# Kernel optimization log

Measured on AMD Instinct MI355X. Metric: run time of the kernel, lower is better.

## Reference

```python
import jax, jax.numpy as jnp
from jax import lax

D_MODEL = 1024
BATCH = 2
SEQ = 8192
DEPTH = 4
DEC_BATCH = 32
DEC_SEQ = 1
PAST_LEN = 8192

HEAD_DIM = 64
N_ATT_HEADS = D_MODEL // (2 * HEAD_DIM)
N_RWKV_HEADS = D_MODEL // HEAD_DIM - N_ATT_HEADS
ATT_W = N_ATT_HEADS * HEAD_DIM
RWKV_W = N_RWKV_HEADS * HEAD_DIM
LORA_DECAY = 64
LORA_ICLR = 64
LORA_GATE = 128
LORA_VRES = 32
ATT_COLS = 3 * ATT_W
RWKV_COLS = 3 * RWKV_W + LORA_DECAY + LORA_ICLR + LORA_GATE
DILATED_PATTERNS = ((128, 1), (512, 4), (2048, 16))
WINDOW_MAX = max(w for w, _ in DILATED_PATTERNS)
BAND_BLOCK = 128
ROPE_THETA = 10000.0
D_FF = 4 * D_MODEL
DEEPNORM_ALPHA = (2.0 * DEPTH) ** 0.25
DEEPNORM_BETA = (8.0 * DEPTH) ** -0.25
LN_EPS = 1e-5
GN_EPS = 64e-5
RMS_EPS = 1e-6
F32 = jnp.float32


def layer_norm(x, g, b):
    xf = x.astype(F32)
    mu = xf.mean(-1, keepdims=True)
    var = jnp.square(xf - mu).mean(-1, keepdims=True)
    return ((xf - mu) * lax.rsqrt(var + LN_EPS) * g.astype(F32) + b.astype(F32)).astype(x.dtype)


def rope(x, pos):
    half = HEAD_DIM // 2
    inv = ROPE_THETA ** (-jnp.arange(half, dtype=F32) * (2.0 / HEAD_DIM))
    ang = pos.astype(F32)[:, None] * inv[None, :]
    cos = jnp.cos(ang)[None, :, None, :]
    sin = jnp.sin(ang)[None, :, None, :]
    xf = x.astype(F32)
    x1, x2 = xf[..., :half], xf[..., half:]
    return jnp.concatenate([x1 * cos - x2 * sin, x1 * sin + x2 * cos], -1).astype(x.dtype)


def combine_dilations(outs, lses):
    wts = jax.nn.softmax(jnp.stack(lses, 0), axis=0)
    return jnp.einsum('pbth,pbthd->bthd', wts, jnp.stack(outs, 0))


def dilated_band_attention(q, k, v, dilation, n_back):
    B, T, H, Dh = q.shape
    span = dilation * BAND_BLOCK
    Tp = -(-T // span) * span
    M = Tp // dilation
    nb = M // BAND_BLOCK

    def to_blocks(a):
        a = jnp.pad(a, ((0, 0), (0, Tp - T), (0, 0), (0, 0)))
        a = a.reshape(B, M, dilation, H, Dh).transpose(0, 2, 1, 3, 4)
        return a.reshape(B, dilation, nb, BAND_BLOCK, H, Dh)

    def with_prev(a):
        prev = jnp.pad(a[:, :, :-1], ((0, 0), (0, 0), (1, 0), (0, 0), (0, 0), (0, 0)))
        return jnp.concatenate([prev, a], axis=3)

    qb = to_blocks(q)
    kb = with_prev(to_blocks(k))
    vb = with_prev(to_blocks(v))
    s = jnp.einsum('brnqhd,brnkhd->brnhqk', qb, kb, preferred_element_type=F32) * (HEAD_DIM ** -0.5)
    qi = jnp.arange(BAND_BLOCK)
    ki = jnp.arange(2 * BAND_BLOCK) - BAND_BLOCK
    dist = qi[:, None] - ki[None, :]
    key_m = jnp.arange(nb)[:, None] * BAND_BLOCK + ki[None, :]
    valid = ((dist >= 0) & (dist <= n_back))[None] & (key_m >= 0)[:, None, :]
    s = jnp.where(valid[None, None, :, None], s, -jnp.inf)
    mx = s.max(-1, keepdims=True)
    e = jnp.exp(s - mx)
    den = e.sum(-1, keepdims=True)
    o = jnp.einsum('brnhqk,brnkhd->brnhqd', e, vb.astype(F32)) / den
    lse = (mx + jnp.log(den))[..., 0]
    o = o.transpose(0, 1, 2, 4, 3, 5).reshape(B, dilation, M, H, Dh)
    o = o.transpose(0, 2, 1, 3, 4).reshape(B, Tp, H, Dh)[:, :T]
    lse = lse.transpose(0, 1, 2, 4, 3).reshape(B, dilation, M, H)
    lse = lse.transpose(0, 2, 1, 3).reshape(B, Tp, H)[:, :T]
    return o, lse


def dilated_attention_prompt(q, k, v):
    outs, lses = [], []
    for window, dilation in DILATED_PATTERNS:
        o, l = dilated_band_attention(q, k, v, dilation, window // dilation)
        outs.append(o)
        lses.append(l)
    return combine_dilations(outs, lses)


def dilated_attention_decode(q, k_new, v_new, k_buf, v_buf):
    L = k_buf.shape[1]
    S = q.shape[1]
    k_ext = jnp.concatenate([k_buf.astype(k_new.dtype), k_new], axis=1)
    v_ext = jnp.concatenate([v_buf.astype(v_new.dtype), v_new], axis=1)
    outs, lses = [], []
    for window, dilation in DILATED_PATTERNS:
        offs = jnp.arange(window // dilation + 1) * dilation
        idx = L + jnp.arange(S)[:, None] - offs[None, :]
        valid = idx >= 0
        idx = jnp.maximum(idx, 0)
        kg = jnp.take(k_ext, idx, axis=1)
        vg = jnp.take(v_ext, idx, axis=1)
        s = jnp.einsum('bshd,bsjhd->bshj', q, kg, preferred_element_type=F32) * (HEAD_DIM ** -0.5)
        s = jnp.where(valid[None, :, None, :], s, -jnp.inf)
        mx = s.max(-1, keepdims=True)
        e = jnp.exp(s - mx)
        den = e.sum(-1, keepdims=True)
        outs.append(jnp.einsum('bshj,bsjhd->bshd', e, vg.astype(F32)) / den)
        lses.append((mx + jnp.log(den))[..., 0])
    return combine_dilations(outs, lses)


def token_shift(p, p_prev0, mu):
    prev = jnp.concatenate([p_prev0[:, None], p[:, :-1]], axis=1)
    return p + (prev - p) * mu


def rwkv7_time_mix(z, v_first, wkv0, lp):
    B, T, _ = z.shape
    H, N = N_RWKV_HEADS, HEAD_DIM
    z = z.astype(F32)
    r = z[..., :RWKV_W]
    k = z[..., RWKV_W:2 * RWKV_W]
    v = z[..., 2 * RWKV_W:3 * RWKV_W]
    o = 3 * RWKV_W
    w_lo = z[..., o:o + LORA_DECAY]
    o += LORA_DECAY
    a_lo = z[..., o:o + LORA_ICLR]
    o += LORA_ICLR
    g_lo = z[..., o:o + LORA_GATE]
    w = -jax.nn.softplus(-(lp['decay_base'].astype(F32) + jnp.tanh(w_lo) @ lp['decay_up'].astype(F32))) - 0.5
    decay = jnp.exp(-jnp.exp(w))
    a = jax.nn.sigmoid(lp['iclr_base'].astype(F32) + a_lo @ lp['iclr_up'].astype(F32))
    g = jax.nn.sigmoid(g_lo) @ lp['gate_up'].astype(F32)
    if v_first is None:
        v_first = v
    else:
        vres_lo = z[..., RWKV_COLS:]
        v = v + (v_first - v) * jax.nn.sigmoid(lp['vres_base'].astype(F32) + vres_lo @ lp['vres_up'].astype(F32))
    kk = (k * lp['key_scale_k'].astype(F32)).reshape(B, T, H, N)
    kk = kk / jnp.maximum(jnp.sqrt(jnp.sum(kk * kk, -1, keepdims=True)), 1e-12)
    k = k * (1.0 + (a - 1.0) * lp['key_scale_a'].astype(F32))
    rh, kh, vh = (t.reshape(B, T, H, N) for t in (r, k, v))
    dh, ah = decay.reshape(B, T, H, N), a.reshape(B, T, H, N)

    def step(S, inp):
        r_t, w_t, k_t, v_t, a_t, b_t = inp
        sa = jnp.einsum('bhvk,bhk->bhv', S, a_t)
        S = S * w_t[:, :, None, :] + sa[..., None] * b_t[:, :, None, :] + v_t[..., None] * k_t[:, :, None, :]
        return S, jnp.einsum('bhvk,bhk->bhv', S, r_t)

    xs = tuple(jnp.moveaxis(t, 1, 0) for t in (rh, dh, kh, vh, -kk, kk * ah))
    S_T, y = lax.scan(step, wkv0.astype(F32), xs)
    y = jnp.moveaxis(y, 0, 1)
    mu = y.mean(-1, keepdims=True)
    var = jnp.square(y - mu).mean(-1, keepdims=True)
    y = ((y - mu) * lax.rsqrt(var + GN_EPS)).reshape(B, T, RWKV_W)
    y = y * lp['gn_g'].astype(F32) + lp['gn_b'].astype(F32)
    bonus = jnp.sum(rh * kh * lp['bonus_rk'].astype(F32).reshape(H, N), -1, keepdims=True) * vh
    y = (y + bonus.reshape(B, T, RWKV_W)) * g
    return y, v_first, S_T


def hybrid_layer(x, pos, x_prev, wkv0, kv_buf, v_first, lp):
    B, T, _ = x.shape
    w_comb = lp['w_in']
    p = x @ w_comb
    q = p[..., :ATT_W].reshape(B, T, N_ATT_HEADS, HEAD_DIM)
    k = p[..., ATT_W:2 * ATT_W].reshape(B, T, N_ATT_HEADS, HEAD_DIM)
    v = p[..., 2 * ATT_W:ATT_COLS].reshape(B, T, N_ATT_HEADS, HEAD_DIM)
    q, k = rope(q, pos), rope(k, pos)
    if kv_buf is None:
        att = dilated_attention_prompt(q, k, v)
    else:
        att = dilated_attention_decode(q, k, v, kv_buf[0], kv_buf[1])
    att = att.reshape(B, T, ATT_W)
    att = att * lax.rsqrt(jnp.mean(jnp.square(att), -1, keepdims=True) + RMS_EPS) * lp['att_gain'].astype(F32)
    pr = p[..., ATT_COLS:]
    if x_prev is None:
        prev0 = jnp.zeros((B, pr.shape[-1]), pr.dtype)
    else:
        prev0 = x_prev.astype(x.dtype) @ w_comb[:, ATT_COLS:]
    z = token_shift(pr, prev0, lp['shift_mu'])
    rw, v_first, S_T = rwkv7_time_mix(z, v_first, wkv0, lp)
    mix = jnp.concatenate([att.astype(x.dtype), rw.astype(x.dtype)], -1) @ lp['w_out']
    x1 = layer_norm(DEEPNORM_ALPHA * x + mix, lp['ln1_g'], lp['ln1_b'])
    h = jnp.square(jax.nn.relu(x1 @ lp['w_ff_up'])) @ lp['w_ff_down']
    y = layer_norm(DEEPNORM_ALPHA * x1 + h, lp['ln2_g'], lp['ln2_b'])
    return y, x[:, -1], S_T, k, v, v_first


def setup_inputs(seed: int = 0) -> dict:
    key = jax.random.key(seed)
    ks = iter(jax.random.split(key, 40))

    def nrm(shape, scale):
        return jax.random.normal(next(ks), shape, F32) * scale

    def unif(shape, lo, hi):
        return jax.random.uniform(next(ks), shape, F32, lo, hi)

    kv_len = min(WINDOW_MAX, PAST_LEN)
    p_main = ATT_COLS + RWKV_COLS
    return {
        "x_prompt": nrm((BATCH, SEQ, D_MODEL), 1.0),
        "x_sample": nrm((DEC_BATCH, DEC_SEQ, D_MODEL), 1.0),
        "state_shift": nrm((DEPTH, DEC_BATCH, D_MODEL), 1.0),
        "state_wkv": nrm((DEPTH, DEC_BATCH, N_RWKV_HEADS, HEAD_DIM, HEAD_DIM), 0.5),
        "cache_k": nrm((DEPTH, DEC_BATCH, kv_len, N_ATT_HEADS, HEAD_DIM), 1.0),
        "cache_v": nrm((DEPTH, DEC_BATCH, kv_len, N_ATT_HEADS, HEAD_DIM), 1.0),
        "w_in": nrm((DEPTH, D_MODEL, p_main), D_MODEL ** -0.5),
        "w_vres_in": nrm((DEPTH - 1, D_MODEL, LORA_VRES), D_MODEL ** -0.5),
        "shift_mu": unif((DEPTH, RWKV_COLS), 0.1, 0.9),
        "vres_mu": unif((DEPTH - 1, LORA_VRES), 0.1, 0.9),
        "decay_base": unif((DEPTH, RWKV_W), -6.0, 0.0),
        "decay_up": nrm((DEPTH, LORA_DECAY, RWKV_W), 0.05),
        "iclr_base": nrm((DEPTH, RWKV_W), 0.2),
        "iclr_up": nrm((DEPTH, LORA_ICLR, RWKV_W), 0.5 * LORA_ICLR ** -0.5),
        "gate_up": nrm((DEPTH, LORA_GATE, RWKV_W), LORA_GATE ** -0.5),
        "vres_base": 1.0 + nrm((DEPTH - 1, RWKV_W), 0.1),
        "vres_up": nrm((DEPTH - 1, LORA_VRES, RWKV_W), 0.1),
        "key_scale_k": 0.85 + nrm((DEPTH, RWKV_W), 0.05),
        "key_scale_a": 1.0 + nrm((DEPTH, RWKV_W), 0.05),
        "bonus_rk": nrm((DEPTH, RWKV_W), 0.1),
        "gn_g": 1.0 + nrm((DEPTH, RWKV_W), 0.05),
        "gn_b": nrm((DEPTH, RWKV_W), 0.02),
        "att_gain": 1.0 + nrm((DEPTH, ATT_W), 0.05),
        "w_out": nrm((DEPTH, D_MODEL, D_MODEL), DEEPNORM_BETA * D_MODEL ** -0.5),
        "ln1_g": 1.0 + nrm((DEPTH, D_MODEL), 0.05),
        "ln1_b": nrm((DEPTH, D_MODEL), 0.02),
        "w_ff_up": nrm((DEPTH, D_MODEL, D_FF), D_MODEL ** -0.5),
        "w_ff_down": nrm((DEPTH, D_FF, D_MODEL), DEEPNORM_BETA * D_FF ** -0.5),
        "ln2_g": 1.0 + nrm((DEPTH, D_MODEL), 0.05),
        "ln2_b": nrm((DEPTH, D_MODEL), 0.02),
    }
# ... rest of the reference not shown
```

## Files before the change

### kernel.hip

```cpp
#include <hip/hip_runtime.h>
#include <cstdio>
#include <cstdint>
#include <cmath>
namespace pg8 {
#define PG8_LAS __attribute__((address_space(3)))
typedef unsigned short bf16_t;
typedef short bf16x8 __attribute__((ext_vector_type(8)));
typedef float f32x4 __attribute__((ext_vector_type(4)));
typedef unsigned u32x4 __attribute__((ext_vector_type(4)));
constexpr int BM = 256, BK = 64, HALF = 128, HTB = HALF * BK * 2  , STAGE_BYTES = 8 * HTB, NXCD = 8, WGM = 8;

__host__ __device__ __forceinline__ int lds_byte(int r, int c) { const int st = (r >> 4) * 2 + (c >> 5), rr = r & 15, cc = c & 31, ob = rr * 64 + cc * 2; return st * 1024 + (ob ^ (((ob >> 9) & 1) << 5)); }
__host__ __device__ __forceinline__ void stage_rc(int b, int& R, int& C) { const int st = b / 1024, sb = b % 1024, swz = sb ^ (((sb >> 9) & 1) << 5); R = (st >> 1) * 16 + swz / 64; C = (st & 1) * 32 + (swz % 64) / 2; }
__host__ __device__ __forceinline__ int perm32(int rho) { const int n = rho >> 4, i = rho & 15; return 8 * (i >> 2) + 4 * n + (i & 3); }

struct Unit { int pm, pn; };
struct Gemm { const bf16_t* A; const bf16_t* Bt; int M, N, K; };

struct StaticOrder {
    int nM, nN, nwg, G, c;
    __host__ __device__ void init(int M, int N, int G_, int c_) { nM = M / BM; nN = N / BM; nwg = nM * nN; G = G_; c = c_; }
    __host__ __device__ bool next(int i, Unit& u) const {
        const long L = (long)i * G + c; if (L >= nwg) return false;
        int wgid = (int)L; { const int q = nwg / NXCD, r = nwg % NXCD, xcd = wgid % NXCD, off = wgid / NXCD; wgid = (xcd < r ? xcd * (q + 1) : r * (q + 1) + (xcd - r) * q) + off; }
// ... 444 lines not shown
        unsigned nloc = b.st[0], nx = b.st[1];
        if (nloc == 0u) { xcd_barrier_complete(bar, b.x, nloc, nx); b.st[0] = nloc; b.st[1] = nx; }
        const unsigned old = xb_add(&bar[XB_XSUB(b.x)], 1u);
        const unsigned gen = old / nloc;
        if (old + 1u == (gen + 1u) * nloc) {
            __builtin_amdgcn_fence(__ATOMIC_RELEASE, "agent");
            asm volatile("s_waitcnt vmcnt(0)" ::: "memory");
            const unsigned og = xb_add(&bar[XB_TOP], 1u);
            const unsigned tg = og / nx;
            if (og + 1u == (tg + 1u) * nx) xb_add(&bar[XB_TOPGEN], 1u);
            else XB_SPIN(xb_ld(&bar[XB_TOPGEN]) == tg, bar);
            __builtin_amdgcn_fence(__ATOMIC_ACQUIRE, "agent");
            xb_add(&bar[XB_XGEN(b.x)], 1u);
            asm volatile("s_waitcnt vmcnt(0)" ::: "memory");
        } else {
            XB_SPIN(xb_ld(&bar[XB_XGEN(b.x)]) == gen, bar);
            __builtin_amdgcn_fence(__ATOMIC_ACQUIRE, "agent");
            asm volatile("s_waitcnt vmcnt(0)" ::: "memory");
        }
    }
    __syncthreads();
}
struct Args { const float* in[30]; float* out; unsigned char* ws; };
struct Frame {
    unsigned char* lds;
    volatile LAS unsigned* MISC;
    gu32* ctl;
    int tid, lane, wave, vcu, G, gw, NGW;
    const float* const* in; float* out; unsigned char* ws;
};
template <bool SWAP>
DI void p0_transpose_item(const float* W, int ldw, int K, int csrc0, bf16* WT, int row_off, const float* gsc, LAS float* scr, int kb, int nb, int lane, float* csum = nullptr, int ncs = 0, const float* bsh = nullptr) {
    const int k0 = 64 * kb, n0 = 32 * nb;
    float s1 = 0.f, s2 = 0.f;
    float wv[32], gk = 1.f, bk = 0.f;
#pragma unroll
    for (int i = 0; i < 32; ++i) wv[i] = W[(size_t)(k0 + 2 * i + (lane >> 5)) * ldw + csrc0 + n0 + (lane & 31)];
    if (gsc) gk = gsc[k0 + lane]; if (bsh) bk = bsh[k0 + lane];
#pragma unroll
    for (int i = 0; i < 32; ++i) { const int kk = 2 * i + (lane >> 5); float v = wv[i]; s2 += v * __shfl(bk, kk); v *= __shfl(gk, kk); s1 += rbf(v); scr[kk * 33 + (lane & 31)] = v; }
    if (csum) { s1 += __shfl_xor(s1, 32); s2 += __shfl_xor(s2, 32); if (lane < 32) { int dr = n0 + lane; if (SWAP) dr = orig2lgcl(dr); csum[(size_t)(kb * 2 + 0) * ncs + row_off + dr] = s1; csum[(size_t)(kb * 2 + 1) * ncs + row_off + dr] = s2; } }
    LDS_WAIT(); asm volatile("" ::: "memory");
    const int c = lane & 7;
#pragma unroll
    for (int j = 0; j < 4; ++j) { const int n = (lane >> 3) + 8 * j; const LAS float* s = scr + (8 * c) * 33 + n;
        v4u o; o.x = pk2(s[0 * 33], s[1 * 33]); o.y = pk2(s[2 * 33], s[3 * 33]); o.z = pk2(s[4 * 33], s[5 * 33]); o.w = pk2(s[6 * 33], s[7 * 33]);
        int dr = n0 + n; if (SWAP) dr = orig2lgcl(dr);
        *(v4u*)(WT + (size_t)(row_off + dr) * K + k0 + 8 * c) = o; }
    LDS_WAIT(); asm volatile("" ::: "memory");
}
DI void p0_prologue(Frame& F) {
    LAS float* scr = (LAS float*)((LAS unsigned char*)F.lds + F.wave * 16384);
    const float* const* in = F.in; unsigned char* ws = F.ws;
    constexpr int I_IN = 16 * 104, I_VR = 16, I_INU = 16 * 56, I_OUT = 16 * 32, I_UP = 16 * 128, I_DN = 64 * 32;
    constexpr int I_L = I_IN + I_VR + I_INU + I_VR + I_OUT + I_UP + I_DN;
    for (int it = F.gw; it < DEPTH * I_L; it += F.NGW) {
        const int l = it / I_L; int r = it % I_L;
        const float* g2p = l > 0 ? in[28] + (size_t)(l - 1) * DM : nullptr;
        bf16* win = (bf16*)(ws + WS_WIN) + (size_t)l * NIN * DM; bf16* winu = (bf16*)(ws + WS_WINU) + (size_t)l * NRWU * DM;
        if (r < I_IN) { const int kb = r / 104, nb = r % 104; const float* W = in[6] + (size_t)l * DM * 3328;
            float* cs = l > 0 ? (float*)(ws + WS_CSUM) + (size_t)l * 32 * NIN : nullptr; const float* b2p = l > 0 ? in[29] + (size_t)(l - 1) * DM : nullptr;
            if (nb < 32) p0_transpose_item<true>(W, 3328, DM, 0, win, 0, g2p, scr, kb, nb, F.lane, cs, NIN, b2p); else p0_transpose_item<false>(W, 3328, DM, 0, win, 0, g2p, scr, kb, nb, F.lane, cs, NIN, b2p); continue; } r -= I_IN;
        if (r < I_VR) { if (l > 0) p0_transpose_item<false>(in[7] + (size_t)(l - 1) * DM * 32, 32, DM, 0, win, 3328, g2p, scr, r, 0, F.lane, (float*)(ws + WS_CSUM) + (size_t)l * 32 * NIN, NIN, in[29] + (size_t)(l - 1) * DM); continue; } r -= I_VR;
        if (r < I_INU) { const int kb = r / 56, nb = r % 56; p0_transpose_item<false>(in[6] + (size_t)l * DM * 3328, 3328, DM, RW0, winu, 0, nullptr, scr, kb, nb, F.lane); continue; } r -= I_INU;
        if (r < I_VR) { if (l > 0) p0_transpose_item<false>(in[7] + (size_t)(l - 1) * DM * 32, 32, DM, 0, winu, 1792, nullptr, scr, r, 0, F.lane); continue; } r -= I_VR;
        if (r < I_OUT) { p0_transpose_item<false>(in[23] + (size_t)l * DM * DM, DM, DM, 0, (bf16*)(ws + WS_WOUT) + (size_t)l * DM * DM, 0, nullptr, scr, r / 32, r % 32, F.lane); continue; } r -= I_OUT;
        if (r < I_UP) { p0_transpose_item<false>(in[26] + (size_t)l * DM * FFD, FFD, DM, 0, (bf16*)(ws + WS_WUP) + (size_t)l * FFD * DM, 0, in[24] + (size_t)l * DM, scr, r / 128, r % 128, F.lane, (float*)(ws + WS_CSUP) + (size_t)l * 32 * FFD, FFD, in[25] + (size_t)l * DM); continue; } r -= I_UP;
        p0_transpose_item<false>(in[27] + (size_t)l * FFD * DM, DM, FFD, 0, (bf16*)(ws + WS_WDN) + (size_t)l * DM * FFD, 0, nullptr, scr, r / 32, r % 32, F.lane);
    }
    for (int m0 = F.gw; m0 < M; m0 += 4 * F.NGW) { f32x4 v[4][4];
#pragma unroll
        for (int q = 0; q < 4; ++q) { const f32x4* xr = (const f32x4*)(in[0] + (size_t)(m0 + q * F.NGW) * DM) + F.lane;
#pragma unroll
            for (int j = 0; j < 4; ++j) v[q][j] = xr[64 * j]; }
// ... 455 lines not shown
        { const size_t sb_ = ((size_t)seq * NSEG + gp) * 4096;
#pragma unroll
          for (int mb = 0; mb < 4; ++mb) qc[mb] = *(const f32x4*)(QSEG + sb_ + (size_t)(16 * rb + fr) * 64 + 16 * mb + 4 * fq); }
        if (gp + 1 < g) P2_LOAD(pn, gp + 1);
        bf16x8 bh[2], bl[2]; split_hl(S[0], S[1], bh[0], bl[0]); split_hl(S[2], S[3], bh[1], bl[1]);
#pragma unroll
        for (int mb = 0; mb < 4; ++mb) { f32x4 acc = {0.f, 0.f, 0.f, 0.f};
#pragma unroll
            for (int ks = 0; ks < 2; ++ks) { bf16x8 ah, al; split_hl(pc[mb][ks][0], pc[mb][ks][1], ah, al);
                acc = mfma16(ah, bh[ks], acc); acc = mfma16(al, bh[ks], acc); acc = mfma16(ah, bl[ks], acc); }
            S[mb] = acc + qc[mb]; }
#pragma unroll
        for (int mb = 0; mb < 4; ++mb) {
#pragma unroll
            for (int ks = 0; ks < 2; ++ks) { pc[mb][ks][0] = pn[mb][ks][0]; pc[mb][ks][1] = pn[mb][ks][1]; } }
    }
#undef P2_LOAD
    float* yp = P.YPRE + ((size_t)b * TSEQ + (size_t)g * SEGCH * 16 + 4 * fq) * 512 + h * 64 + 16 * rb + fr;
    chain_run<2>(S, P, seq * NCH + g * SEGCH, SEGCH, rb, yp, lane);
    if (g == NSEG - 1) {
#pragma unroll
        for (int mb = 0; mb < 4; ++mb) *(f32x4*)(wkv_out + (size_t)(16 * rb + fr) * 64 + 16 * mb + 4 * fq) = S[mb];
    }
}
constexpr int GC_GUP = 0, GC_F = 64 * 272, GC_BYTES = 64 * 272 + 256 * 4;
DI void gate_cache_fill(const RwkvP& P, int h, LAS unsigned char* gc, int tid) {
#pragma unroll
    for (int q = 0; q < 2; ++q) { const int idx = tid + 512 * q, row = idx >> 4, ch = idx & 15;
        *(LAS v4u*)(gc + GC_GUP + row * 272 + ch * 16) = *(const v4u*)(P.gupT + (size_t)(h * 64 + row) * 128 + ch * 8); }
    LAS float* f = (LAS float*)(gc + GC_F);
    if (tid < 64) { f[tid] = P.gng[h * 64 + tid]; f[64 + tid] = P.gnb[h * 64 + tid]; }
    if (tid >= 64 && tid < 192) f[128 + tid - 64] = P.mu[1664 + tid - 64];
}
DI void rwkv_b3_unit(const RwkvP& P, int unit, const LAS unsigned char* gc, int lane) {
    asm volatile("" : "+v"(lane));
    const int fr = lane & 15, fq = lane >> 4;
    const int seq = unit >> 9, c = unit & 511, b = seq >> 3, h = seq & 7;
    const size_t row = (size_t)b * TSEQ + 16 * c + fr;
    const bool hasprev = (c | fr) != 0;
    const bf16* crp = P.PR + row * PRP; const bf16* prp = hasprev ? crp - PRP : P.ZROW;
    const f32x4 z4 = {0.f, 0.f, 0.f, 0.f};
    const LAS float* gf = (const LAS float*)(gc + GC_F);
    bf16x8 sg[4];
#pragma unroll
    for (int ks = 0; ks < 4; ++ks) { float z[8]; lerp8(crp, prp, 1664 + 8 * fq + 32 * ks, gf + 128 + 8 * fq + 32 * ks, z);
        sg[ks] = pk8(fsigmoid(z[0]), fsigmoid(z[1]), fsigmoid(z[2]), fsigmoid(z[3]), fsigmoid(z[4]), fsigmoid(z[5]), fsigmoid(z[6]), fsigmoid(z[7])); }
    f32x4 g[4], y[4]; float s = 0.f;
#pragma unroll
    for (int mb = 0; mb < 4; ++mb) { f32x4 a = z4;
#pragma unroll
        for (int ks = 0; ks < 4; ++ks) a = mfma16(*(const LAS bf16x8*)(gc + GC_GUP + (16 * mb + fr) * 272 + 16 * fq + 64 * ks), sg[ks], a);
        g[mb] = a;
        y[mb] = *(const f32x4*)(P.YPRE + row * 512 + h * 64 + 16 * mb + 4 * fq); s += (y[mb][0] + y[mb][1]) + (y[mb][2] + y[mb][3]); }
    s += __shfl_xor(s, 16); s += __shfl_xor(s, 32);
    const float mean = s * (1.f / 64.f); float q = 0.f;
#pragma unroll
    for (int mb = 0; mb < 4; ++mb) { y[mb] = y[mb] - mean; q += (y[mb][0] * y[mb][0] + y[mb][1] * y[mb][1]) + (y[mb][2] * y[mb][2] + y[mb][3] * y[mb][3]); }
    q += __shfl_xor(q, 16); q += __shfl_xor(q, 32);
    const float rstd = 1.0f / sqrtf(q * (1.f / 64.f) + GN_EPS);
    const float bon = P.BON[row * 8 + h];
#pragma unroll
    for (int mb = 0; mb < 4; ++mb) { const int cl = 16 * mb + 4 * fq, ch = h * 64 + cl;
        const f32x4 gg = *(const LAS f32x4*)(gf + cl), gb = *(const LAS f32x4*)(gf + 64 + cl); const v2u vw = *(const v2u*)(P.VV + row * 512 + ch);
        const f32x4 v = {bflo(vw.x), bfhi(vw.x), bflo(vw.y), bfhi(vw.y)};
        const f32x4 o = (y[mb] * rstd * gg + gb + v * bon) * g[mb];
        v2u w; w.x = pk2(o[0], o[1]); w.y = pk2(o[2], o[3]); *(v2u*)(P.MIX + row * 1024 + 512 + ch) = w; }
}
DI f32x16 dec_gemm(const bf16* A, const bf16* Wt, int K, LAS float* red  , int wave, int lane) {
    const int r = lane & 31, h = lane >> 5, kw = K >> 3;
    const bf16* ap = A + (size_t)r * K + wave * kw + 8 * h; const bf16* bp = Wt + (size_t)r * K + wave * kw + 8 * h;
    f32x16 acc; for (int i = 0; i < 16; ++i) acc[i] = 0.f;
#pragma unroll 16
    for (int k = 0; k < kw; k += 16) acc = mfma32(ld8(ap + k), ld8(bp + k), acc);
    __syncthreads();
#pragma unroll
    for (int i = 0; i < 16; ++i) red[(wave * 16 + i) * 64 + lane] = acc[i];
    __syncthreads();
    if (wave == 0) {
#pragma unroll
        for (int i = 0; i < 16; ++i) { float s = 0.f;
#pragma unroll
            for (int w = 0; w < 8; ++w) s += red[(w * 16 + i) * 64 + lane];
            asm volatile("" : "+v"(s) :: "memory"); acc[i] = s; } }
    return acc;
}
DI void dec_row_stats(const float* st, LAS float* sc, int lane) {
    if (lane < 32) { float s = 0.f, q = 0.f; const f32x4* p = (const f32x4*)(st + (size_t)lane * 64);
#pragma unroll
        for (int i = 0; i < 16; ++i) { const f32x4 v = p[i]; s += v[0] + v[2]; q += v[1] + v[3]; if ((i & 3) == 3) asm volatile("" : "+v"(s), "+v"(q) :: "memory"); }
        const float mu = s * (1.f / 1024.f), var = fmaxf(q * (1.f / 1024.f) - mu * mu, 0.f); sc[2 * lane] = mu; sc[2 * lane + 1] = 1.0f / sqrtf(var + LN_EPS); }
    LDS_WAIT();
}
struct DecP {
    unsigned char* dec; int l;
    const float* xs;
    const float *c1in, *c2in, *c1up, *c2up, *g1, *b1, *g2p, *b2p;
    const bf16 *win, *winu, *wout, *wup, *wdn;
    float* out;
};
// ... 78 lines not shown
    for (int e = 0; e < 4; ++e) { o4[e] += __shfl_xor(o4[e], 16); o4[e] += __shfl_xor(o4[e], 32); }
    const float p0 = fexp(s0 - mg); den += p0; o4 = (o4 + vn * p0) * (1.0f / den); mx = mg;
    if (g == 0) *(f32x4*)((float*)(D.dec + DEC_OP) + ((size_t)p * MD + bd) * 512 + h * 64 + 4 * dq) = o4;
    if (lane == 0) ((float*)(D.dec + DEC_LSE))[((size_t)p * MD + bd) * 8 + h] = mx + __logf(den);
}
DI void dec_rwkv_task(const DecP& D, const float* const* in, int bd, int h, LAS float* sv  , int lane) {
    const int l = D.l, ch = h * 64 + lane;
    const float* PD = (const float*)(D.dec + DEC_PD) + (size_t)bd * NIN + RW0; const float* PS = (const float*)(D.dec + DEC_PS) + (size_t)bd * NRWU;
    const float* mu = in[8] + (size_t)l * 1792;
    auto zf = [&](int col) { const float pr = PD[col], pv = PS[col]; return pr + (pv - pr) * mu[col]; };
    const float zr = zf(ch), zk = zf(512 + ch), zv0 = zf(1024 + ch);
    float vl = 0.f; if (l > 0 && lane < 32) { const float pr = PD[1792 + lane], pv = PS[1792 + lane]; vl = pr + (pv - pr) * in[9][(size_t)(l - 1) * 32 + lane]; }
    sv[lane] = ftanh(zf(1536 + lane)); sv[64 + lane] = zf(1600 + lane); sv[128 + lane] = fsigmoid(zf(1664 + lane)); sv[192 + lane] = fsigmoid(zf(1728 + lane)); sv[256 + lane] = vl;
    LDS_WAIT();
    float dw = 0.f, da = 0.f, dv = 0.f, gt = 0.f;
    const float* du = in[11] + (size_t)l * 64 * 512 + ch; const float* iu = in[13] + (size_t)l * 64 * 512 + ch; const float* gu = in[14] + (size_t)l * 128 * 512 + ch;
#pragma unroll 2
    for (int m4 = 0; m4 < 16; ++m4) { const f32x4 a = *(const LAS f32x4*)(sv + 4 * m4), b = *(const LAS f32x4*)(sv + 64 + 4 * m4), c = *(const LAS f32x4*)(sv + 128 + 4 * m4), d = *(const LAS f32x4*)(sv + 192 + 4 * m4);
#pragma unroll
        for (int e = 0; e < 4; ++e) { const int m = 4 * m4 + e; dw += a[e] * du[(size_t)m * 512]; da += b[e] * iu[(size_t)m * 512]; gt += c[e] * gu[(size_t)m * 512] + d[e] * gu[(size_t)(64 + m) * 512]; } }
    if (l > 0) { const float* vu = in[16] + (size_t)(l - 1) * 32 * 512 + ch;
#pragma unroll
        for (int m4 = 0; m4 < 8; ++m4) { const f32x4 a = *(const LAS f32x4*)(sv + 256 + 4 * m4);
#pragma unroll
            for (int e = 0; e < 4; ++e) dv += a[e] * vu[(size_t)(4 * m4 + e) * 512]; } }
    const float w = -fsoftplus(-(in[10][(size_t)l * 512 + ch] + dw)) - 0.5f, decay = fexp(-fexp(w));
    const float a = fsigmoid(in[12][(size_t)l * 512 + ch] + da);
    float* VFD = (float*)(D.dec + DEC_VF) + (size_t)bd * 512 + ch;
    float v = zv0; if (l == 0) *VFD = zv0; else v = zv0 + (*VFD - zv0) * fsigmoid(in[15][(size_t)(l - 1) * 512 + ch] + dv);
    const float kr = zk * in[17][(size_t)l * 512 + ch]; const float kn = kr / fmaxf(sqrtf(wave_sum(kr * kr)), 1e-12f);
    const float k2 = zk * (1.f + (a - 1.f) * in[18][(size_t)l * 512 + ch]);
    const float bon = wave_sum(zr * k2 * in[19][(size_t)l * 512 + ch]);
    LDS_WAIT();
    sv[320 + lane] = -kn; sv[384 + lane] = decay; sv[448 + lane] = kn * a; sv[512 + lane] = k2; sv[576 + lane] = zr;
    LDS_WAIT();
    const float* S0 = in[3] + ((((size_t)l * MD + bd) * NH + h) * 64 + lane) * 64;
    float* So = D.out + O_WKS + ((((size_t)l * MD + bd) * NH + h) * 64 + lane) * 64;
    float sa = 0.f;
    { f32x4 Sr[16];
#pragma unroll
      for (int q = 0; q < 16; ++q) Sr[q] = *(const f32x4*)(S0 + 4 * q);
#pragma unroll
      for (int q = 0; q < 16; ++q) { const f32x4 a4 = *(const LAS f32x4*)(sv + 320 + 4 * q); sa += (Sr[q][0] * a4[0] + Sr[q][1] * a4[1]) + (Sr[q][2] * a4[2] + Sr[q][3] * a4[3]); } }
    asm volatile("" ::: "memory");
    float y = 0.f;
#pragma unroll 8
    for (int q = 0; q < 16; ++q) { const f32x4 s0 = *(const f32x4*)(S0 + 4 * q); const f32x4 w4 = *(const LAS f32x4*)(sv + 384 + 4 * q), b4 = *(const LAS f32x4*)(sv + 448 + 4 * q), k4 = *(const LAS f32x4*)(sv + 512 + 4 * q), r4 = *(const LAS f32x4*)(sv + 576 + 4 * q);
        const f32x4 s4 = s0 * w4 + b4 * sa + k4 * v; *(f32x4*)(So + 4 * q) = s4; y += (s4[0] * r4[0] + s4[1] * r4[1]) + (s4[2] * r4[2] + s4[3] * r4[3]); }
    const float mean = wave_sum(y) * (1.f / 64.f), dy = y - mean, var = wave_sum(dy * dy) * (1.f / 64.f);
    const float o = (dy * (1.0f / sqrtf(var + GN_EPS)) * in[20][(size_t)l * 512 + ch] + in[21][(size_t)l * 512 + ch] + bon * v) * gt;
    ((float*)(D.dec + DEC_MIX))[(size_t)bd * DM + 512 + ch] = o;
    LDS_WAIT();
}
DI void dec_finalize_row(const DecP& D, const float* gain, int bd, int lane) {
    const int h = lane >> 3; const float* L = (const float*)(D.dec + DEC_LSE); const float* OPD = (const float*)(D.dec + DEC_OP);
    const float l0 = L[((size_t)0 * MD + bd) * 8 + h], l1 = L[((size_t)1 * MD + bd) * 8 + h], l2 = L[((size_t)2 * MD + bd) * 8 + h];
    const float mx = fmaxf(l0, fmaxf(l1, l2)); float w0 = fexp(l0 - mx), w1 = fexp(l1 - mx), w2 = fexp(l2 - mx); const float inv = 1.0f / (w0 + w1 + w2); w0 *= inv; w1 *= inv; w2 *= inv;
    float v[8]; float ss = 0.f;
#pragma unroll
    for (int e = 0; e < 8; ++e) { v[e] = w0 * OPD[((size_t)0 * MD + bd) * 512 + lane * 8 + e] + w1 * OPD[((size_t)1 * MD + bd) * 512 + lane * 8 + e] + w2 * OPD[((size_t)2 * MD + bd) * 512 + lane * 8 + e]; ss += v[e] * v[e]; }
    ss = wave_sum(ss); const float rinv = 1.0f / sqrtf(ss * (1.f / 512.f) + RMS_EPS);
    bf16* MB = (bf16*)(D.dec + DEC_MIXB) + (size_t)bd * DM; const float* MX = (const float*)(D.dec + DEC_MIX) + (size_t)bd * DM + 512;
#pragma unroll
    for (int e = 0; e < 8; ++e) { MB[lane * 8 + e] = (bf16)f2bf(v[e] * rinv * gain[lane * 8 + e]); MB[512 + lane * 8 + e] = (bf16)f2bf(MX[lane * 8 + e]); }
}
#ifndef PH_MASK
#define PH_MASK 0x1ff
#endif
#define PH_ON(k) ((PH_MASK >> (k)) & 1)
#ifndef PH_DUP
#define PH_DUP 0
#endif
#define PH_REP(k) for (int rep_ = 0; rep_ < (((PH_DUP >> (k)) & 1) ? 2 : 1); ++rep_)
DI unsigned lds_task_next(volatile LAS unsigned* ctr, int lane) {
    unsigned t = 0; if (lane == 0) t = __hip_atomic_fetch_add((LAS unsigned*)ctr, 1u, __ATOMIC_RELAXED, __HIP_MEMORY_SCOPE_WORKGROUP);
    return (unsigned)__builtin_amdgcn_readfirstlane((int)t);
}
DI DecP make_dec(unsigned char* ws, const float* const* in, float* out, int l) {
    DecP D; D.dec = ws + WS_DEC; D.l = l; D.xs = in[1];
    D.c1in = (const float*)(ws + WS_C1IN) + l * NIN; D.c2in = (const float*)(ws + WS_C2IN) + l * NIN; D.c1up = (const float*)(ws + WS_C1UP) + l * FFD; D.c2up = (const float*)(ws + WS_C2UP) + l * FFD;
    D.g1 = in[24] + (size_t)l * DM; D.b1 = in[25] + (size_t)l * DM; D.g2p = l > 0 ? in[28] + (size_t)(l - 1) * DM : nullptr; D.b2p = l > 0 ? in[29] + (size_t)(l - 1) * DM : nullptr;
// ... 48 lines not shown
            const int p_ = (int)t_ >> 4, idx_ = (int)t_ & 15; \
            const int cls_ = p_ == 0 ? 0 : p_ == 1 ? (idx_ >> 2) : idx_, qblk_ = p_ == 0 ? span_ * 16 + idx_ : p_ == 1 ? span_ * 4 + (idx_ & 3) : span_; \
            attn_task((const bf16*)(ws + WS_QB), (const bf16*)(ws + WS_KB), (const bf16*)(ws + WS_VB), (bf16*)(ws + WS_OP), (float*)(ws + WS_LSE), bh_ >> 3, bh_ & 7, p_, cls_, qblk_, wl_, lane); } } while (0)
        PH_REP(3) {
        if (PH_ON(3))
        {   PHASE_VARS(); const DecP D = make_dec(ws, in, out, l); const RwkvP R = make_rwkv(ws, in, l);
            if (tid_p == 0) F.MISC[0] = 0u;
            if (l == 0) colsum_finish(ws, gw * 64 + lane, F.NGW * 64);
            { LAS unsigned char* wl1 = L3 + wave * 12288; LAS unsigned char* hc = L3 + 8 * 12288;
              head_cache_fill(R, (F.vcu >> 4) & 7, hc, tid_p);
              __syncthreads();
#pragma unroll 1
              for (int i = 0; i < 4; ++i) rwkv_b1_unit(R, F.vcu * 32 + wave + 8 * i, wl1, hc, lane); }
            VM_WAIT(); __syncthreads();
            if (wave >= 4) { const int dt = (int)blockIdx.x * 4 + (wave - 4);
                if (dt < 768) dec_attn_task(D, in[4], in[5], (const float*)(ws + WS_ROPE), dt / 24, (dt % 24) / 3, dt % 3, lane);
                else dec_rwkv_task(D, in, (dt - 768) >> 3, (dt - 768) & 7, (LAS float*)(L3 + wave * 10240), lane); }
            if (wave < 4) chain_pass1(R, (float*)(ws + WS_SEGQ), (float*)(ws + WS_SEGP), F.vcu >> 4, F.vcu & 15, wave, lane);
            ATT_QUEUE();
            if ((PH_DUP >> 12) & 1) { __syncthreads(); if (tid_p == 0) F.MISC[0] = 0u; __syncthreads(); ATT_QUEUE(); }
        }
        GRID_BAR();
        }
        PH_REP(9) {
        if (PH_ON(3))
        {   PHASE_VARS(); const DecP D = make_dec(ws, in, out, l); const RwkvP R = make_rwkv(ws, in, l);
            const int seq = F.vcu >> 4, sg = F.vcu & 15;
            LAS unsigned char* gcache = L3 + 98304; gate_cache_fill(R, seq & 7, gcache, tid_p);
            if (wave < 4) chain_pass23(R, (const float*)(ws + WS_SEGQ), (const float*)(ws + WS_SEGP), seq, sg, wave, out + O_WKP + ((size_t)l * 16 + seq) * 4096, lane);
            else { for (int i = 0; i < 16; ++i) attn_finalize_row((const bf16*)(ws + WS_OP), (const float*)(ws + WS_LSE), in[22] + (size_t)l * 512, (bf16*)(ws + WS_MIX), (int)blockIdx.x * 64 + (wave - 4) * 16 + i, lane);
                if (blockIdx.x < MD && wave == 4) dec_finalize_row(D, in[22] + (size_t)l * 512, (int)blockIdx.x, lane); }
            VM_WAIT(); __syncthreads();
#pragma unroll 1
            for (int i = 0; i < 4; ++i) rwkv_b3_unit(R, seq * NCH + sg * SEGCH + wave + 8 * i, gcache, lane);
        }
        GRID_BAR();
        }

        PH_REP(5) {
        if (PH_ON(5))
        {   PHASE_VARS(); const DecP D = make_dec(ws, in, out, l);
            pg8::Gemm g{(const pg8::bf16_t*)(ws + WS_MIX), (const pg8::bf16_t*)D.wout, M, DM, DM}; pg8::StaticOrder S; S.init(M, DM, F.G, (int)blockIdx.x);
            pg8::EpiRes<false> E{ws, in, out, l};
            pg8::gemm_phase<pg8::EpiRes<false>, pg8::StaticOrder, false, true>((PG8_LAS unsigned char*)L3, g, S, E, tid_p);
            for (int u = rwg; u < 32; u += F.G)
                dec_unit_res((const bf16*)(D.dec + DEC_MIXB), D.wout, DM, u, l == 0, l == 0 ? D.xs : (const float*)(D.dec + DEC_T2), (const float*)(D.dec + DEC_ST2), D.g2p, D.b2p, (float*)(D.dec + DEC_T1), (bf16*)(D.dec + DEC_XB1), (float*)(D.dec + DEC_ST1),
                             out + O_SHS + (size_t)l * MD * DM, dred, dsc, wave, lane);
        }
        GRID_BAR();
        }

        PH_REP(6) {
        if (PH_ON(6))
        {   PHASE_VARS(); const DecP D = make_dec(ws, in, out, l);
            pg8::Gemm g{(const pg8::bf16_t*)(ws + WS_XB1), (const pg8::bf16_t*)D.wup, M, FFD, DM}; pg8::StaticOrder S; S.init(M, FFD, F.G, (int)blockIdx.x);
            pg8::EpiUp E{ws, l};
            pg8::gemm_phase<pg8::EpiUp, pg8::StaticOrder, true, true>((PG8_LAS unsigned char*)L3, g, S, E, tid_p);
            for (int u = rwg; u < 128; u += F.G) dec_unit_up(D, u, dred, dsc, wave, lane);
        }
        GRID_BAR();
        }

        PH_REP(7) {
        if (PH_ON(7))
        {   PHASE_VARS(); const DecP D = make_dec(ws, in, out, l);
            pg8::Gemm g{(const pg8::bf16_t*)(ws + WS_H), (const pg8::bf16_t*)D.wdn, M, DM, FFD}; pg8::StaticOrder S; S.init(M, DM, F.G, (int)blockIdx.x);
            pg8::EpiRes<true> E{ws, in, out, l};
// ... 42 lines not shown
```

Measured before the change: 3.185 ms.

## Coalesce global accesses in weight transpose, RWKV output unit and decode state update

Three access-pattern rewrites. The weight-transpose prologue now loads f32x4 vectors and reduces column sums with shuffles. The RWKV output unit stages the gate inputs, pre-norm outputs and values through per-wave LDS tiles with coalesced 16-byte loads, and writes the mixed output back through LDS as wide stores. The decode RWKV state update is reorganised so each lane reads contiguous row segments of the 64x64 state and reduces dot products with cross-lane shuffles. The goal is to replace scattered per-lane global loads and stores with coalesced vector transactions, at the cost of extra LDS traffic, more shuffles and more waits.

```diff
diff --git a/kernel.hip b/kernel.hip
--- a/kernel.hip
+++ b/kernel.hip
@@ -500,14 +500,23 @@
 template <bool SWAP>
 DI void p0_transpose_item(const float* W, int ldw, int K, int csrc0, bf16* WT, int row_off, const float* gsc, LAS float* scr, int kb, int nb, int lane, float* csum = nullptr, int ncs = 0, const float* bsh = nullptr) {
     const int k0 = 64 * kb, n0 = 32 * nb;
-    float s1 = 0.f, s2 = 0.f;
-    float wv[32], gk = 1.f, bk = 0.f;
-#pragma unroll
-    for (int i = 0; i < 32; ++i) wv[i] = W[(size_t)(k0 + 2 * i + (lane >> 5)) * ldw + csrc0 + n0 + (lane & 31)];
+    f32x4 wv[8]; float gk = 1.f, bk = 0.f;
+    const int lr = lane >> 3, lc = (lane & 7) * 4;
+#pragma unroll
+    for (int i = 0; i < 8; ++i) wv[i] = *(const f32x4*)(W + (size_t)(k0 + 8 * i + lr) * ldw + csrc0 + n0 + lc);
     if (gsc) gk = gsc[k0 + lane]; if (bsh) bk = bsh[k0 + lane];
-#pragma unroll
-    for (int i = 0; i < 32; ++i) { const int kk = 2 * i + (lane >> 5); float v = wv[i]; s2 += v * __shfl(bk, kk); v *= __shfl(gk, kk); s1 += rbf(v); scr[kk * 33 + (lane & 31)] = v; }
-    if (csum) { s1 += __shfl_xor(s1, 32); s2 += __shfl_xor(s2, 32); if (lane < 32) { int dr = n0 + lane; if (SWAP) dr = orig2lgcl(dr); csum[(size_t)(kb * 2 + 0) * ncs + row_off + dr] = s1; csum[(size_t)(kb * 2 + 1) * ncs + row_off + dr] = s2; } }
+    f32x4 s1v = {0.f, 0.f, 0.f, 0.f}, s2v = s1v;
+#pragma unroll
+    for (int i = 0; i < 8; ++i) { const int kk = 8 * i + lr; f32x4 v = wv[i]; s2v = s2v + v * __shfl(bk, kk); v = v * __shfl(gk, kk);
+#pragma unroll
+        for (int e = 0; e < 4; ++e) { s1v[e] += rbf(v[e]); scr[kk * 33 + lc + e] = v[e]; } }
+#pragma unroll
+    for (int o = 8; o < 64; o <<= 1) {
+#pragma unroll
+        for (int e = 0; e < 4; ++e) { s1v[e] += __shfl_xor(s1v[e], o); s2v[e] += __shfl_xor(s2v[e], o); } }
+    if (csum && lane < 8) {
+#pragma unroll
+        for (int e = 0; e < 4; ++e) { int dr = n0 + 4 * lane + e; if (SWAP) dr = orig2lgcl(dr); csum[(size_t)(kb * 2 + 0) * ncs + row_off + dr] = s1v[e]; csum[(size_t)(kb * 2 + 1) * ncs + row_off + dr] = s2v[e]; } }
     LDS_WAIT(); asm volatile("" ::: "memory");
     const int c = lane & 7;
 #pragma unroll
@@ -1029,18 +1038,34 @@
     if (tid < 64) { f[tid] = P.gng[h * 64 + tid]; f[64 + tid] = P.gnb[h * 64 + tid]; }
     if (tid >= 64 && tid < 192) f[128 + tid - 64] = P.mu[1664 + tid - 64];
 }
-DI void rwkv_b3_unit(const RwkvP& P, int unit, const LAS unsigned char* gc, int lane) {
+constexpr int B3_GP = 272, B3_YP = 272, B3_VP = 144, B3_G = 0, B3_Y = 17 * B3_GP, B3_V = B3_Y + 16 * B3_YP, B3_WLDS = B3_V + 16 * B3_VP;
+DI void rwkv_b3_unit(const RwkvP& P, int unit, const LAS unsigned char* gc, LAS unsigned char* wl, int lane) {
     asm volatile("" : "+v"(lane));
     const int fr = lane & 15, fq = lane >> 4;
     const int seq = unit >> 9, c = unit & 511, b = seq >> 3, h = seq & 7;
-    const size_t row = (size_t)b * TSEQ + 16 * c + fr;
-    const bool hasprev = (c | fr) != 0;
-    const bf16* crp = P.PR + row * PRP; const bf16* prp = hasprev ? crp - PRP : P.ZROW;
+    const size_t row0 = (size_t)b * TSEQ + 16 * c;
     const f32x4 z4 = {0.f, 0.f, 0.f, 0.f};
     const LAS float* gf = (const LAS float*)(gc + GC_F);
+    const bf16* row0p = P.PR + row0 * PRP;
+    v4u tg[5], ty[4], tv[2];
+#pragma unroll
+    for (int i = 0; i < 5; ++i) { const int idx = lane + 64 * i; if (idx < 272) { const int rr = idx >> 4, pc = idx & 15; const bf16* rp = (rr == 0 && c == 0) ? P.ZROW : row0p + (rr - 1) * PRP; tg[i] = *(const v4u*)(rp + 1664 + pc * 8); } }
+#pragma unroll
+    for (int i = 0; i < 4; ++i) { const int idx = lane + 64 * i, rr = idx >> 4, pc = idx & 15; ty[i] = *(const v4u*)(P.YPRE + (row0 + rr) * 512 + h * 64 + pc * 4); }
+#pragma unroll
+    for (int i = 0; i < 2; ++i) { const int idx = lane + 64 * i, rr = idx >> 3, pc = idx & 7; tv[i] = *(const v4u*)(P.VV + (row0 + rr) * 512 + h * 64 + pc * 8); }
+    const float bon = P.BON[(row0 + fr) * 8 + h];
+#pragma unroll
+    for (int i = 0; i < 5; ++i) { const int idx = lane + 64 * i; if (idx < 272) { const int rr = idx >> 4, pc = idx & 15; *(LAS v4u*)(wl + B3_G + rr * B3_GP + pc * 16) = tg[i]; } }
+#pragma unroll
+    for (int i = 0; i < 4; ++i) { const int idx = lane + 64 * i, rr = idx >> 4, pc = idx & 15; *(LAS v4u*)(wl + B3_Y + rr * B3_YP + pc * 16) = ty[i]; }
+#pragma unroll
+    for (int i = 0; i < 2; ++i) { const int idx = lane + 64 * i, rr = idx >> 3, pc = idx & 7; *(LAS v4u*)(wl + B3_V + rr * B3_VP + pc * 16) = tv[i]; }
+    LDS_WAIT();
+    const LAS unsigned char* gcr = wl + B3_G + (fr + 1) * B3_GP; const LAS unsigned char* gpr = wl + B3_G + fr * B3_GP;
     bf16x8 sg[4];
 #pragma unroll
-    for (int ks = 0; ks < 4; ++ks) { float z[8]; lerp8(crp, prp, 1664 + 8 * fq + 32 * ks, gf + 128 + 8 * fq + 32 * ks, z);
+    for (int ks = 0; ks < 4; ++ks) { float z[8]; lerp8l(gcr, gpr, (8 * fq + 32 * ks) * 2, gf + 128 + 8 * fq + 32 * ks, z);
         sg[ks] = pk8(fsigmoid(z[0]), fsigmoid(z[1]), fsigmoid(z[2]), fsigmoid(z[3]), fsigmoid(z[4]), fsigmoid(z[5]), fsigmoid(z[6]), fsigmoid(z[7])); }
     f32x4 g[4], y[4]; float s = 0.f;
 #pragma unroll
@@ -1048,20 +1073,24 @@
 #pragma unroll
         for (int ks = 0; ks < 4; ++ks) a = mfma16(*(const LAS bf16x8*)(gc + GC_GUP + (16 * mb + fr) * 272 + 16 * fq + 64 * ks), sg[ks], a);
         g[mb] = a;
-        y[mb] = *(const f32x4*)(P.YPRE + row * 512 + h * 64 + 16 * mb + 4 * fq); s += (y[mb][0] + y[mb][1]) + (y[mb][2] + y[mb][3]); }
+        y[mb] = *(const LAS f32x4*)(wl + B3_Y + fr * B3_YP + (16 * mb + 4 * fq) * 4); s += (y[mb][0] + y[mb][1]) + (y[mb][2] + y[mb][3]); }
     s += __shfl_xor(s, 16); s += __shfl_xor(s, 32);
     const float mean = s * (1.f / 64.f); float q = 0.f;
 #pragma unroll
     for (int mb = 0; mb < 4; ++mb) { y[mb] = y[mb] - mean; q += (y[mb][0] * y[mb][0] + y[mb][1] * y[mb][1]) + (y[mb][2] * y[mb][2] + y[mb][3] * y[mb][3]); }
     q += __shfl_xor(q, 16); q += __shfl_xor(q, 32);
     const float rstd = 1.0f / sqrtf(q * (1.f / 64.f) + GN_EPS);
-    const float bon = P.BON[row * 8 + h];
-#pragma unroll
-    for (int mb = 0; mb < 4; ++mb) { const int cl = 16 * mb + 4 * fq, ch = h * 64 + cl;
-        const f32x4 gg = *(const LAS f32x4*)(gf + cl), gb = *(const LAS f32x4*)(gf + 64 + cl); const v2u vw = *(const v2u*)(P.VV + row * 512 + ch);
+    LDS_WAIT();
+#pragma unroll
+    for (int mb = 0; mb < 4; ++mb) { const int cl = 16 * mb + 4 * fq;
+        const f32x4 gg = *(const LAS f32x4*)(gf + cl), gb = *(const LAS f32x4*)(gf + 64 + cl); const v2u vw = *(const LAS v2u*)(wl + B3_V + fr * B3_VP + cl * 2);
         const f32x4 v = {bflo(vw.x), bfhi(vw.x), bflo(vw.y), bfhi(vw.y)};
         const f32x4 o = (y[mb] * rstd * gg + gb + v * bon) * g[mb];
-        v2u w; w.x = pk2(o[0], o[1]); w.y = pk2(o[2], o[3]); *(v2u*)(P.MIX + row * 1024 + 512 + ch) = w; }
+        v2u w; w.x = pk2(o[0], o[1]); w.y = pk2(o[2], o[3]); *(LAS v2u*)(wl + B3_G + fr * B3_VP + cl * 2) = w; }
+    LDS_WAIT();
+#pragma unroll
+    for (int i = 0; i < 2; ++i) { const int idx = lane + 64 * i, rr = idx >> 3, pc = idx & 7; *(v4u*)(P.MIX + (row0 + rr) * 1024 + 512 + h * 64 + pc * 8) = *(const LAS v4u*)(wl + B3_G + rr * B3_VP + pc * 16); }
+    LDS_WAIT();
 }
 DI f32x16 dec_gemm(const bf16* A, const bf16* Wt, int K, LAS float* red  , int wave, int lane) {
     const int r = lane & 31, h = lane >> 5, kw = K >> 3;
@@ -1206,21 +1235,28 @@
     const float k2 = zk * (1.f + (a - 1.f) * in[18][(size_t)l * 512 + ch]);
     const float bon = wave_sum(zr * k2 * in[19][(size_t)l * 512 + ch]);
     LDS_WAIT();
-    sv[320 + lane] = -kn; sv[384 + lane] = decay; sv[448 + lane] = kn * a; sv[512 + lane] = k2; sv[576 + lane] = zr;
-    LDS_WAIT();
-    const float* S0 = in[3] + ((((size_t)l * MD + bd) * NH + h) * 64 + lane) * 64;
-    float* So = D.out + O_WKS + ((((size_t)l * MD + bd) * NH + h) * 64 + lane) * 64;
-    float sa = 0.f;
-    { f32x4 Sr[16];
-#pragma unroll
-      for (int q = 0; q < 16; ++q) Sr[q] = *(const f32x4*)(S0 + 4 * q);
-#pragma unroll
-      for (int q = 0; q < 16; ++q) { const f32x4 a4 = *(const LAS f32x4*)(sv + 320 + 4 * q); sa += (Sr[q][0] * a4[0] + Sr[q][1] * a4[1]) + (Sr[q][2] * a4[2] + Sr[q][3] * a4[3]); } }
-    asm volatile("" ::: "memory");
-    float y = 0.f;
-#pragma unroll 8
-    for (int q = 0; q < 16; ++q) { const f32x4 s0 = *(const f32x4*)(S0 + 4 * q); const f32x4 w4 = *(const LAS f32x4*)(sv + 384 + 4 * q), b4 = *(const LAS f32x4*)(sv + 448 + 4 * q), k4 = *(const LAS f32x4*)(sv + 512 + 4 * q), r4 = *(const LAS f32x4*)(sv + 576 + 4 * q);
-        const f32x4 s4 = s0 * w4 + b4 * sa + k4 * v; *(f32x4*)(So + 4 * q) = s4; y += (s4[0] * r4[0] + s4[1] * r4[1]) + (s4[2] * r4[2] + s4[3] * r4[3]); }
+    sv[320 + lane] = -kn; sv[384 + lane] = decay; sv[448 + lane] = kn * a; sv[512 + lane] = k2; sv[576 + lane] = zr; sv[640 + lane] = v;
+    LDS_WAIT();
+    const float* S0 = in[3] + (((size_t)l * MD + bd) * NH + h) * 4096;
+    float* So = D.out + O_WKS + (((size_t)l * MD + bd) * NH + h) * 4096;
+    { const int rr = lane >> 4, cq = lane & 15;
+      const f32x4 a4 = *(const LAS f32x4*)(sv + 320 + 4 * cq), w4 = *(const LAS f32x4*)(sv + 384 + 4 * cq), b4 = *(const LAS f32x4*)(sv + 448 + 4 * cq), k4 = *(const LAS f32x4*)(sv + 512 + 4 * cq), r4 = *(const LAS f32x4*)(sv + 576 + 4 * cq);
+      f32x4 Sr[16];
+#pragma unroll
+      for (int q = 0; q < 16; ++q) Sr[q] = *(const f32x4*)(S0 + (size_t)(4 * q + rr) * 64 + 4 * cq);
+#pragma unroll
+      for (int q = 0; q < 16; ++q) { const int i = 4 * q + rr;
+          float sa = (Sr[q][0] * a4[0] + Sr[q][1] * a4[1]) + (Sr[q][2] * a4[2] + Sr[q][3] * a4[3]);
+#pragma unroll
+          for (int o = 1; o < 16; o <<= 1) sa += __shfl_xor(sa, o);
+          const float vi = sv[640 + i];
+          const f32x4 s4 = Sr[q] * w4 + b4 * sa + k4 * vi; *(f32x4*)(So + (size_t)i * 64 + 4 * cq) = s4;
+          float yp = (s4[0] * r4[0] + s4[1] * r4[1]) + (s4[2] * r4[2] + s4[3] * r4[3]);
+#pragma unroll
+          for (int o = 1; o < 16; o <<= 1) yp += __shfl_xor(yp, o);
+          if (cq == 0) sv[704 + i] = yp; } }
+    LDS_WAIT();
+    const float y = sv[704 + lane];
     const float mean = wave_sum(y) * (1.f / 64.f), dy = y - mean, var = wave_sum(dy * dy) * (1.f / 64.f);
     const float o = (dy * (1.0f / sqrtf(var + GN_EPS)) * in[20][(size_t)l * 512 + ch] + in[21][(size_t)l * 512 + ch] + bon * v) * gt;
     ((float*)(D.dec + DEC_MIX))[(size_t)bd * DM + 512 + ch] = o;
@@ -1335,7 +1371,7 @@
                 if (blockIdx.x < MD && wave == 4) dec_finalize_row(D, in[22] + (size_t)l * 512, (int)blockIdx.x, lane); }
             VM_WAIT(); __syncthreads();
 #pragma unroll 1
-            for (int i = 0; i < 4; ++i) rwkv_b3_unit(R, seq * NCH + sg * SEGCH + wave + 8 * i, gcache, lane);
+            for (int i = 0; i < 4; ++i) rwkv_b3_unit(R, seq * NCH + sg * SEGCH + wave + 8 * i, gcache, L3 + wave * 12288, lane);
         }
         GRID_BAR();
         }
```

Measured after the change: 3.148 ms. About the same (-1.2%).
